# Optimization experiments

Hardware: AMD Instinct MI355X
Metric: run time of the kernel (lower is better)

## Reference

```python
"""Hybrid bidirectional encoder trunk (2 interleaved layers) applied to two request groups with shared weights.

Layer i uses token mixer (i mod 2): mixer 0 is a bidirectional RWKV-7 time mixer, mixer 1 is grouped 2-D Fourier (FNet) mixing followed by a linear map.
Every layer is followed by a gated MLP with a centred depthwise convolution (width 3) over positions.
Pre-RMSNorm before each sub-layer, plain residual adds, one final RMSNorm. 16 learned meta tokens are prepended and dropped from the outputs.

Inputs:  x_prompt (BATCH, SEQ, D_MODEL), x_sample (DEC_BATCH, DEC_SEQ, D_MODEL), plus weights.
Outputs: (y_prompt (BATCH, SEQ, D_MODEL), y_sample (DEC_BATCH, DEC_SEQ, D_MODEL)).
"""
import jax, jax.numpy as jnp
from jax import lax

D_MODEL = 1024
BATCH = 32
SEQ = 2048
DEPTH = 2
DEC_BATCH = 16
DEC_SEQ = 4096

N_META = 16
N_MIXERS = 2
N_RWKV = (DEPTH + 1) // 2
N_FNET = DEPTH // 2
HEAD_SIZE = 64
N_HEADS = D_MODEL // HEAD_SIZE
DECAY_LORA = 64
AAA_LORA = 64
GATE_LORA = 160
N_MU = 6
FNET_GROUPS = 8
FNET_GROUP_DIM = D_MODEL // FNET_GROUPS
D_FF = 2816
CONV_WIDTH = 3
RMS_EPS = 1e-6
GN_EPS = 64e-5


def rmsnorm(x, g):
    xf = x.astype(jnp.float32)
    y = xf * lax.rsqrt(jnp.mean(xf * xf, axis=-1, keepdims=True) + RMS_EPS)
    return (y * g.astype(jnp.float32)).astype(x.dtype)


def split_heads(z):
    return z.reshape(z.shape[:-1] + (N_HEADS, HEAD_SIZE))


def _wkv_step(S, inp):
    r, decay, k, v, avec, b = inp
    sa = jnp.einsum('bhij,bhj->bhi', S, avec)
    S = S * decay[..., None, :] + sa[..., :, None] * b[..., None, :] + v[..., :, None] * k[..., None, :]
    out = jnp.einsum('bhij,bhj->bhi', S, r)
    return S, out


def wkv_scan(r, decay, k, v, avec, b, reverse):
    B, T, H, N = r.shape
    xs = tuple(jnp.moveaxis(z, 1, 0) for z in (r, decay, k, v, avec, b))
    S0 = jnp.zeros((B, H, N, N), jnp.float32)
    _, out = lax.scan(_wkv_step, S0, xs, reverse=reverse)
    return jnp.moveaxis(out, 0, 1)


def rwkv7_time_mix(h, mu, w_rkv, w0, w1, w2, a0, a1, a2, g1, g2, k_k, k_a, r_k, gn_w, gn_b, w_o):
    B, T, D = h.shape
    f32 = jnp.float32
    hp = jnp.pad(h, ((0, 0), (1, 1), (0, 0)))
    xx = 0.5 * (hp[:, :-2] + hp[:, 2:]) - h
    xr, xw, xk, xv, xa, xg = [h + xx * mu[i] for i in range(N_MU)]
    r = xr @ w_rkv[0]
    k = xk @ w_rkv[1]
    v = xv @ w_rkv[2]
    g = jax.nn.sigmoid(xg @ g1) @ g2
    w_lin = w0[:, None, None, :] + jnp.einsum('zbtr,zrd->zbtd', jnp.tanh(jnp.einsum('btd,zdr->zbtr', xw, w1)), w2)
    w_log = -jax.nn.softplus(-w_lin.astype(f32)) - 0.5
    decay = jnp.exp(-jnp.exp(w_log))
    a = jax.nn.sigmoid((a0[:, None, None, :] + jnp.einsum('zbtr,zrd->zbtd', jnp.einsum('btd,zdr->zbtr', xa, a1), a2)).astype(f32))
    rf = split_heads(r.astype(f32))
    vf = split_heads(v.astype(f32))
    kf = k.astype(f32)
    kk = split_heads(kf * k_k.astype(f32))
    kk = kk / jnp.maximum(jnp.sqrt(jnp.sum(kk * kk, axis=-1, keepdims=True)), 1e-12)
    k_dir = split_heads(kf[None] * (1.0 + (a - 1.0) * k_a.astype(f32)))
    b_dir = kk[None] * split_heads(a)
    decay_h = split_heads(decay)
    o_fwd = wkv_scan(rf, decay_h[0], k_dir[0], vf, -kk, b_dir[0], reverse=False)
    o_bwd = wkv_scan(rf, decay_h[1], k_dir[1], vf, -kk, b_dir[1], reverse=True)
    o = o_fwd + o_bwd
    mean = jnp.mean(o, axis=-1, keepdims=True)
    var = jnp.mean(jnp.square(o - mean), axis=-1, keepdims=True)
    o = ((o - mean) * lax.rsqrt(var + GN_EPS)).reshape(B, T, D) * gn_w.astype(f32) + gn_b.astype(f32)
    bonus = jnp.sum(jnp.sum(rf[None] * k_dir * r_k.astype(f32), axis=-1, keepdims=True), axis=0)
    o = o + (bonus * vf).reshape(B, T, D)
    return (o.astype(h.dtype) * g) @ w_o


def fourier_mix(h, w_f):
    B, T, D = h.shape
    hg = h.astype(jnp.float32).reshape(B, T, FNET_GROUPS, FNET_GROUP_DIM)
    f = jnp.fft.fftn(hg, axes=(1, 3), norm='ortho').real
    return f.reshape(B, T, D).astype(h.dtype) @ w_f


def conv_glu_ffn(h, w_in, conv_w, conv_b, w_out):
    u = h @ w_in
    act_in, lin = u[..., :D_FF], u[..., D_FF:]
    p = jnp.pad(act_in, ((0, 0), (1, 1), (0, 0)))
    c = p[:, :-2] * conv_w[0] + p[:, 1:-1] * conv_w[1] + p[:, 2:] * conv_w[2] + conv_b
    return (jax.nn.silu(c) * lin) @ w_out


def trunk(x, meta_tokens, norm_mix, norm_ffn, norm_final,
          rwkv_mu, rwkv_w_rkv, rwkv_w0, rwkv_w1, rwkv_w2, rwkv_a0, rwkv_a1, rwkv_a2,
          rwkv_g1, rwkv_g2, rwkv_k_k, rwkv_k_a, rwkv_r_k, rwkv_gn_w, rwkv_gn_b, rwkv_w_o,
          fnet_w_o, ffn_w_in, ffn_conv_w, ffn_conv_b, ffn_w_out):
    B = x.shape[0]
    meta = jnp.broadcast_to(meta_tokens.astype(x.dtype)[None], (B, N_META, D_MODEL))
    h = jnp.concatenate([meta, x], axis=1)
    for i in range(DEPTH):
        hn = rmsnorm(h, norm_mix[i])
        j = i // N_MIXERS
        if i % N_MIXERS == 0:
            h = h + rwkv7_time_mix(hn, rwkv_mu[j], rwkv_w_rkv[j], rwkv_w0[j], rwkv_w1[j], rwkv_w2[j],
                                   rwkv_a0[j], rwkv_a1[j], rwkv_a2[j], rwkv_g1[j], rwkv_g2[j],
                                   rwkv_k_k[j], rwkv_k_a[j], rwkv_r_k[j], rwkv_gn_w[j], rwkv_gn_b[j], rwkv_w_o[j])
        else:
            h = h + fourier_mix(hn, fnet_w_o[j])
        h = h + conv_glu_ffn(rmsnorm(h, norm_ffn[i]), ffn_w_in[i], ffn_conv_w[i], ffn_conv_b[i], ffn_w_out[i])
    return rmsnorm(h, norm_final)[:, N_META:]


def setup_inputs(seed: int = 0) -> dict:
    key = jax.random.key(seed)
    ks = jax.random.split(key, 32)
    nrm = jax.random.normal
    D = D_MODEL
    return {
        'x_prompt': nrm(ks[0], (BATCH, SEQ, D), jnp.float32),
        'x_sample': nrm(ks[1], (DEC_BATCH, DEC_SEQ, D), jnp.float32),
        'meta_tokens': nrm(ks[2], (N_META, D), jnp.float32),
        'norm_mix': 1.0 + 0.02 * nrm(ks[3], (DEPTH, D), jnp.float32),
        'norm_ffn': 1.0 + 0.02 * nrm(ks[4], (DEPTH, D), jnp.float32),
        'norm_final': 1.0 + 0.02 * nrm(ks[5], (D,), jnp.float32),
        'rwkv_mu': jax.random.uniform(ks[6], (N_RWKV, N_MU, D), jnp.float32),
        'rwkv_w_rkv': nrm(ks[7], (N_RWKV, 3, D, D), jnp.float32) * D ** -0.5,
        'rwkv_w0': jax.random.uniform(ks[8], (N_RWKV, 2, D), jnp.float32, -5.0, 1.0),
        'rwkv_w1': nrm(ks[9], (N_RWKV, 2, D, DECAY_LORA), jnp.float32) * D ** -0.5,
        'rwkv_w2': nrm(ks[10], (N_RWKV, 2, DECAY_LORA, D), jnp.float32) * 0.1 * DECAY_LORA ** -0.5,
        'rwkv_a0': 0.5 * nrm(ks[11], (N_RWKV, 2, D), jnp.float32),
        'rwkv_a1': nrm(ks[12], (N_RWKV, 2, D, AAA_LORA), jnp.float32) * D ** -0.5,
        'rwkv_a2': nrm(ks[13], (N_RWKV, 2, AAA_LORA, D), jnp.float32) * 0.1 * AAA_LORA ** -0.5,
        'rwkv_g1': nrm(ks[14], (N_RWKV, D, GATE_LORA), jnp.float32) * D ** -0.5,
        'rwkv_g2': nrm(ks[15], (N_RWKV, GATE_LORA, D), jnp.float32) * GATE_LORA ** -0.5,
        'rwkv_k_k': 0.85 + 0.02 * nrm(ks[16], (N_RWKV, D), jnp.float32),
        'rwkv_k_a': 1.0 + 0.02 * nrm(ks[17], (N_RWKV, D), jnp.float32),
        'rwkv_r_k': 0.1 * nrm(ks[18], (N_RWKV, N_HEADS, HEAD_SIZE), jnp.float32),
        'rwkv_gn_w': 1.0 + 0.02 * nrm(ks[19], (N_RWKV, D), jnp.float32),
        'rwkv_gn_b': 0.02 * nrm(ks[20], (N_RWKV, D), jnp.float32),
        'rwkv_w_o': nrm(ks[21], (N_RWKV, D, D), jnp.float32) * D ** -0.5,
        'fnet_w_o': nrm(ks[22], (N_FNET, D, D), jnp.float32) * D ** -0.5,
        'ffn_w_in': nrm(ks[23], (DEPTH, D, 2 * D_FF), jnp.float32) * D ** -0.5,
        'ffn_conv_w': nrm(ks[24], (DEPTH, CONV_WIDTH, D_FF), jnp.float32) * CONV_WIDTH ** -0.5,
        'ffn_conv_b': 0.02 * nrm(ks[25], (DEPTH, D_FF), jnp.float32),
        'ffn_w_out': nrm(ks[26], (DEPTH, D_FF, D), jnp.float32) * D_FF ** -0.5,
    }


def reference(x_prompt, x_sample, meta_tokens, norm_mix, norm_ffn, norm_final,
              rwkv_mu, rwkv_w_rkv, rwkv_w0, rwkv_w1, rwkv_w2, rwkv_a0, rwkv_a1, rwkv_a2,
              rwkv_g1, rwkv_g2, rwkv_k_k, rwkv_k_a, rwkv_r_k, rwkv_gn_w, rwkv_gn_b, rwkv_w_o,
              fnet_w_o, ffn_w_in, ffn_conv_w, ffn_conv_b, ffn_w_out):
    y_prompt = trunk(x_prompt, meta_tokens, norm_mix, norm_ffn, norm_final,
                     rwkv_mu, rwkv_w_rkv, rwkv_w0, rwkv_w1, rwkv_w2, rwkv_a0, rwkv_a1, rwkv_a2,
                     rwkv_g1, rwkv_g2, rwkv_k_k, rwkv_k_a, rwkv_r_k, rwkv_gn_w, rwkv_gn_b, rwkv_w_o,
                     fnet_w_o, ffn_w_in, ffn_conv_w, ffn_conv_b, ffn_w_out)
    y_sample = trunk(x_sample, meta_tokens, norm_mix, norm_ffn, norm_final,
                     rwkv_mu, rwkv_w_rkv, rwkv_w0, rwkv_w1, rwkv_w2, rwkv_a0, rwkv_a1, rwkv_a2,
                     rwkv_g1, rwkv_g2, rwkv_k_k, rwkv_k_a, rwkv_r_k, rwkv_gn_w, rwkv_gn_b, rwkv_w_o,
                     fnet_w_o, ffn_w_in, ffn_conv_w, ffn_conv_b, ffn_w_out)
    return (y_prompt, y_sample)
```

## Files before the change

kernel.hip:

```cpp
#include <hip/hip_runtime.h>
#include <hip/hip_cooperative_groups.h>
#include <cstdio>
namespace cg = cooperative_groups;

#ifndef MK_PER_PHASE
#define MK_PER_PHASE 0
#endif

#define LAS __attribute__((address_space(3)))
typedef unsigned short bf16_t;
typedef short bf16x8 __attribute__((ext_vector_type(8)));
typedef float f32x4 __attribute__((ext_vector_type(4)));
typedef unsigned u32x4 __attribute__((ext_vector_type(4)));
typedef unsigned u32x2 __attribute__((ext_vector_type(2)));
typedef float f32x2 __attribute__((ext_vector_type(2)));
typedef const __attribute__((address_space(4))) unsigned* cptr;

constexpr int D = 1024, DFF = 2816, NMETA = 16;
constexpr int RP = 33024;
constexpr int MT = RP / 256;
constexpr size_t SLOT = (size_t)RP * D * 2;
constexpr int NSLOT = 13;
constexpr size_t O_WRKV = NSLOT * SLOT;
constexpr size_t O_G1 = O_WRKV + (size_t)3072 * 1024 * 2;
// ... 264 lines not shown
            for (int b = 0; b < 2; ++b)
#pragma unroll
                for (int m = 0; m < 4; ++m)
#pragma unroll
                    for (int n = 0; n < 2; ++n) acc[a][b][m][n] = (f32x4){0.f, 0.f, 0.f, 0.f};
        cur = nxt; cA = nA; cB = nB; ++ui;
    }
    PG8_WAIT_V(0);
    if (wr == 0) PG8_BAR;
    PG8_BAR;
#undef PG8_SA
#undef PG8_SB
#undef PG8_STAGE
#undef PG8_LDA
#undef PG8_LDB
#undef PG8_MMA
#undef PG8_WAIT_V
#undef PG8_WAIT_L
#undef PG8_BAR
#undef PG8_SCHED
}

__device__ __forceinline__ void tr_job(LAS float* tile, const float* src, int K, int N, unsigned char* dst, int ldk, int koff, int Kpad, int Npad, const float* scale, int& cnt, int stride_start, int G) {
    const int tk = Kpad / 64, tn = Npad / 64, ntile = tk * tn; const int tid = ltid();
    for (int it = 0; it < ntile; ++it, ++cnt) {
        if ((cnt % G) != stride_start) continue;
        const int k0 = (it / tn) * 64, n0 = (it % tn) * 64;
        __syncthreads();
        { const int tx = tid & 63, ty = tid >> 6;
#pragma unroll
            for (int i = 0; i < 8; ++i) { const int kd = k0 + ty + 8 * i, ks = kd - koff, n = n0 + tx; float v = 0.f;
                if (ks >= 0 && ks < K && n < N) { v = src[(size_t)ks * N + n]; if (scale) v *= scale[ks]; }
                tile[(ty + 8 * i) * 65 + tx] = v; } }
        __syncthreads();
        { const int n = tid >> 3, kc = (tid & 7) * 8; u32x4 o;
#pragma unroll
            for (int i = 0; i < 4; ++i) o[i] = pk2(tile[(kc + 2 * i) * 65 + n], tile[(kc + 2 * i + 1) * 65 + n]);
            *(u32x4*)(dst + ((size_t)(n0 + n) * ldk + k0 + kc) * 2) = o; }
    }
}

__device__ __forceinline__ void prep_phase(LAS unsigned char* lds, const Params& p) {
    LAS float* tile = (LAS float*)lds; unsigned char* ws = p.ws; int cnt = 0; const int b = blockIdx.x, G = gridDim.x;
    for (int i = 0; i < 3; ++i) tr_job(tile, p.in[7] + (size_t)i * D * D, D, D, ws + O_WRKV + (size_t)i * D * D * 2, 1024, 0, 1024, 1024, nullptr, cnt, b, G);
    tr_job(tile, p.in[14], D, 160, ws + O_G1, 1024, 0, 1024, 256, nullptr, cnt, b, G);
    tr_job(tile, p.in[9], D, 64, ws + O_W1, 1024, 0, 1024, 64, nullptr, cnt, b, G);
    tr_job(tile, p.in[9] + D * 64, D, 64, ws + O_W1 + (size_t)64 * 1024 * 2, 1024, 0, 1024, 192, nullptr, cnt, b, G);
    tr_job(tile, p.in[12], D, 64, ws + O_A1, 1024, 0, 1024, 64, nullptr, cnt, b, G);
    tr_job(tile, p.in[12] + D * 64, D, 64, ws + O_A1 + (size_t)64 * 1024 * 2, 1024, 0, 1024, 192, nullptr, cnt, b, G);
    for (int z = 0; z < 2; ++z) {
        tr_job(tile, p.in[10] + (size_t)z * 64 * D, 64, D, ws + O_L2 + (size_t)z * 1024 * 256 * 2, 256, z * 64, 256, 1024, nullptr, cnt, b, G);
        tr_job(tile, p.in[13] + (size_t)z * 64 * D, 64, D, ws + O_L2 + (size_t)(2 + z) * 1024 * 256 * 2, 256, (2 + z) * 64, 256, 1024, nullptr, cnt, b, G);
    }
    tr_job(tile, p.in[15], 160, D, ws + O_G2, 256, 0, 256, 1024, nullptr, cnt, b, G);
    tr_job(tile, p.in[21], D, D, ws + O_WO, 1024, 0, 1024, 1024, nullptr, cnt, b, G);
    tr_job(tile, p.in[22], D, D, ws + O_WF, 1024, 0, 1024, 1024, nullptr, cnt, b, G);
    for (int l = 0; l < 2; ++l) {
        tr_job(tile, p.in[23] + (size_t)l * D * 5632, D, 5632, ws + O_WIN + (size_t)l * 5632 * 1024 * 2, 1024, 0, 1024, 5632, p.in[4] + l * D, cnt, b, G);
        tr_job(tile, p.in[26] + (size_t)l * DFF * D, DFF, D, ws + O_WOUT + (size_t)l * 1024 * DFF * 2, DFF, 0, DFF, 1024, nullptr, cnt, b, G);
    }
    const size_t gt = (size_t)blockIdx.x * 512 + ltid(), NT = (size_t)gridDim.x * 512;
    const float* nm1 = p.in[3] + D;
    for (size_t e = gt; e < (size_t)2048 * 128; e += NT) {
        const int rr = (int)(e >> 7), c0 = (int)(e & 127) * 8; const int cs = rr >> 10, ch = rr & 1023; float v[8];
#pragma unroll
        for (int i = 0; i < 8; ++i) { const int c = c0 + i; float val = 0.f;
            if ((c >> 7) == (ch >> 7)) { const int m = ((ch & 127) * (c & 127)) & 127; float sn, cn; sincospif((float)m * (1.f / 64.f), &sn, &cn); val = (cs ? sn : cn) * nm1[c] * 0.08838834764831845f; }
            v[i] = val; }
        u32x4 o; o[0] = pk2(v[0], v[1]); o[1] = pk2(v[2], v[3]); o[2] = pk2(v[4], v[5]); o[3] = pk2(v[6], v[7]);
        *(u32x4*)(ws + O_CHD + e * 16) = o;
    }
    for (int ty = 0; ty < 2; ++ty) {
        const int T = ty ? 4112 : 2064, Tp = ty ? TP_S : TP_P, Mp = ty ? MP_S : MP_P; const int rowv = 2 * Tp / 8;
        unsigned char* dst = ws + (ty ? O_DFTS : O_DFTP); const float isq = rsqrtf((float)T), invT = 2.f / (float)T;
        for (size_t e = gt; e < (size_t)Mp * rowv; e += NT) {
            const int k = (int)(e / rowv), kk0 = (int)(e % rowv) * 8; float v[8];
#pragma unroll
            for (int i = 0; i < 8; ++i) { const int kk = kk0 + i; const int issin = kk >= Tp, t = issin ? kk - Tp : kk; float val = 0.f;
                if (k < T && (issin ? (t >= 1 && t <= T / 2 - 1) : (t <= T / 2))) { const int m = (int)(((long)k * t) % T); float sn, cn; sincospif((float)m * invT, &sn, &cn); val = (issin ? -sn : cn) * isq; }
                v[i] = val; }
            u32x4 o; o[0] = pk2(v[0], v[1]); o[1] = pk2(v[2], v[3]); o[2] = pk2(v[4], v[5]); o[3] = pk2(v[6], v[7]);
            *(u32x4*)(dst + e * 16) = o;
        }
    }
}

__device__ __forceinline__ void ea_load_row(const Params& p, const Ctx& c, int s, int pos, int lane, float (&v)[16]) {
    if (pos < 0 || pos >= c.T) {
#pragma unroll
        for (int i = 0; i < 16; ++i) v[i] = 0.f;
        return; }
    const float* src = pos < NMETA ? p.in[2] + (size_t)pos * D : c.x + ((size_t)s * (c.T - NMETA) + (pos - NMETA)) * D;
#pragma unroll
    for (int j = 0; j < 4; ++j) { const f32x4 t = *(const f32x4*)(src + j * 256 + lane * 4); v[4 * j] = t[0]; v[4 * j + 1] = t[1]; v[4 * j + 2] = t[2]; v[4 * j + 3] = t[3]; }
}
__device__ __forceinline__ void ea_store_row(unsigned char* base, size_t row, int lane, const float (&v)[16]) {
#pragma unroll
    for (int j = 0; j < 4; ++j) { u32x2 o; o[0] = pk2(v[4 * j], v[4 * j + 1]); o[1] = pk2(v[4 * j + 2], v[4 * j + 3]); *(u32x2*)(base + (row * 1024 + j * 256 + lane * 4) * 2) = o; }
}
__device__ __forceinline__ void ea_norm(float (&v)[16], const float (&nw)[16]) {
    float ss = 0.f;
#pragma unroll
    for (int i = 0; i < 16; ++i) ss += v[i] * v[i];
    ss = wave_sum(ss); const float rs = rsqrtf(ss * (1.f / 1024.f) + 1e-6f);
#pragma unroll
    for (int i = 0; i < 16; ++i) v[i] = v[i] * rs * nw[i];
}
__device__ __forceinline__ void phase_mix(const Params& p, const Ctx& c) {
    const int wave = __builtin_amdgcn_readfirstlane(ltid() >> 6), lane = ltid() & 63;
    const int gw = blockIdx.x * 8 + wave, NW = gridDim.x * 8;
    float nw[16];
#pragma unroll
    for (int j = 0; j < 4; ++j) { const f32x4 t = *(const f32x4*)(p.in[3] + j * 256 + lane * 4); nw[4 * j] = t[0]; nw[4 * j + 1] = t[1]; nw[4 * j + 2] = t[2]; nw[4 * j + 3] = t[3]; }
    const int nstrips = c.R / 16, spq = c.T / 16;
    for (int st = gw; st < nstrips; st += NW) {
        const int s = st / spq, pos0 = (st - s * spq) * 16; const size_t row0 = (size_t)st * 16;
        float prev[16], cur[16], nx[16];
        ea_load_row(p, c, s, pos0 - 1, lane, prev); ea_norm(prev, nw);
        ea_load_row(p, c, s, pos0, lane, cur); ea_store_row(slot(p, 0), row0, lane, cur); ea_norm(cur, nw);
        for (int i = 0; i < 16; ++i) {
            ea_load_row(p, c, s, pos0 + i + 1, lane, nx);
            if (i < 15) ea_store_row(slot(p, 0), row0 + i + 1, lane, nx);
            ea_norm(nx, nw);
            float xx[16], o[16];
#pragma unroll
            for (int e = 0; e < 16; ++e) xx[e] = 0.5f * (prev[e] + nx[e]) - cur[e];
            for (int m = 0; m < 6; ++m) {
#pragma unroll
                for (int j = 0; j < 4; ++j) { const f32x4 t = *(const f32x4*)(p.in[6] + m * D + j * 256 + lane * 4);
#pragma unroll
                    for (int e = 0; e < 4; ++e) o[4 * j + e] = cur[4 * j + e] + xx[4 * j + e] * t[e]; }
                ea_store_row(slot(p, 1 + m), row0 + i, lane, o); }
#pragma unroll
            for (int e = 0; e < 16; ++e) { prev[e] = cur[e]; cur[e] = nx[e]; }
        }
    }
}

__device__ __forceinline__ void phase_prescan(const Params& p, const Ctx& c) {
    const int wave = __builtin_amdgcn_readfirstlane(ltid() >> 6), lane = ltid() & 63;
    const int gw = blockIdx.x * 8 + wave, NW = gridDim.x * 8; const int ch0 = lane * 16;
    float kkw[16], kaw[16], rkw[16];
    load16f(p.in[16] + ch0, kkw); load16f(p.in[17] + ch0, kaw); load16f(p.in[18] + ch0, rkw);
    float* bonus = (float*)(p.ws + O_BONUS);
    for (int row = gw; row < c.R; row += NW) {
        const size_t e = (size_t)row * 1024 + ch0;
        float k[16], a0[16], a1[16], r[16];
        load16bf(slot(p, 8), e, k); load16bf(slot(p, 3), e, a0); load16bf(slot(p, 4), e, a1); load16bf(slot(p, 7), e, r);
        float kk[16], n2 = 0.f;
#pragma unroll
        for (int i = 0; i < 16; ++i) { kk[i] = k[i] * kkw[i]; n2 += kk[i] * kk[i]; }
        n2 += __shfl_xor(n2, 1); n2 += __shfl_xor(n2, 2);
        const float inv = 1.f / fmaxf(sqrtf(n2), 1e-12f);
        float bon = 0.f;
#pragma unroll
        for (int i = 0; i < 16; ++i) { kk[i] *= inv; const float kd0 = k[i] * (1.f + (a0[i] - 1.f) * kaw[i]), kd1 = k[i] * (1.f + (a1[i] - 1.f) * kaw[i]);
            bon += r[i] * (kd0 + kd1) * rkw[i]; }
        bon += __shfl_xor(bon, 1); bon += __shfl_xor(bon, 2);
        if ((lane & 3) == 0) bonus[(size_t)row * 16 + (lane >> 2)] = bon;
        store16bf(slot(p, 6), e, kk);
    }
}

__device__ __forceinline__ float half_sum(float x) {
    const unsigned a = __float_as_uint(x); auto r = __builtin_amdgcn_permlane32_swap(a, a, false, false);
    return __uint_as_float(r[0]) + __uint_as_float(r[1]);
}
__device__ __forceinline__ float ldbf(const unsigned char* base, int idx) { return __uint_as_float(((unsigned)((const bf16_t*)base)[idx]) << 16); }
__device__ __forceinline__ float quarter_sum(float x) {
    const unsigned a = __float_as_uint(x); auto r = __builtin_amdgcn_permlane16_swap(a, a, false, false);
    return half_sum(__uint_as_float(r[0]) + __uint_as_float(r[1]));
}
template <int RPL, int JP, int RING>
__device__ __forceinline__ void scan_items(LAS unsigned char* lds, const Params& p, const Ctx& c) {
    constexpr int LR = 64 / JP, NJ = 64 / JP, ROWS = LR * RPL, WPS = 64 / ROWS, NQ = NJ / 4, BQ = RPL == 2 ? 1 : 2, NB = NQ / BQ;
    const int tid = ltid(); const int wave = __builtin_amdgcn_readfirstlane(tid >> 6), lane = tid & 63;
    const int nitem = c.nseq * 32 * WPS; const int lr = lane % LR, jp = lane / LR;
    LAS float* wb = (LAS float*)(lds + wave * 16384);
    LAS float* oring = wb + 1024;
    for (int w = blockIdx.x + gridDim.x * wave; w < nitem; w += gridDim.x * 8) {
        const int q = w / WPS, rq = w % WPS; const int dir = q & 1, hh = (q >> 1) & 15, s = q >> 5;
        const size_t e0 = (size_t)s * c.T * 1024 + hh * 64;
        const unsigned char* Rb = slot(p, 7) + e0 * 2; const unsigned char* Kkb = slot(p, 6) + e0 * 2; const unsigned char* Vb = slot(p, 9) + e0 * 2;
        const unsigned char* Ngb = slot(p, 1 + dir) + e0 * 2; const unsigned char* Bdb = slot(p, 3 + dir) + e0 * 2;
        const unsigned char* Kdb = slot(p, 8) + e0 * 2; unsigned char* Ob = slot(p, 11 + dir) + e0 * 2;
        const float kaj = p.in[17][hh * 64 + lane];
        const int vrow0 = rq * ROWS + lr;
        const int step = dir ? -2048 : 2048; const long ro0 = dir ? (long)(c.T - 1) * 2048 : 0;
        f32x2 S2[RPL][NJ / 2];
#pragma unroll
        for (int a_ = 0; a_ < RPL; ++a_)
#pragma unroll
            for (int j = 0; j < NJ / 2; ++j) S2[a_][j] = (f32x2){0.f, 0.f};
        float xr[RING][5 + RPL];
#define SCAN_LD(dst, tt) do { const int _t = (tt) < c.T ? (tt) : c.T - 1; const long _r = ro0 + (long)_t * step; \
            dst[0] = ldbf(Kkb + _r, lane); dst[1] = ldbf(Ngb + _r, lane); dst[2] = ldbf(Bdb + _r, lane); dst[3] = ldbf(Kdb + _r, lane); dst[4] = ldbf(Rb + _r, lane); \
            _Pragma("unroll") for (int _a = 0; _a < RPL; ++_a) dst[5 + _a] = ldbf(Vb + _r, vrow0 + _a * LR); } while (0)
#define SCAN_RD4(dst, base, jj) do { _Pragma("unroll") for (int _h = 0; _h < BQ; ++_h) { dst[4 * _h] = ((const LAS f32x4*)((base) + 64))[(jj) + _h]; dst[4 * _h + 1] = ((const LAS f32x4*)((base) + 128))[(jj) + _h]; \
            dst[4 * _h + 2] = ((const LAS f32x4*)((base) + 192))[(jj) + _h]; dst[4 * _h + 3] = ((const LAS f32x4*)((base) + 256))[(jj) + _h]; } } while (0)
        float vi[RPL];
        { float x[5 + RPL]; SCAN_LD(x, 0); wb[lane] = x[0]; wb[64 + lane] = x[1]; wb[128 + lane] = x[0] * x[2]; wb[192 + lane] = x[3] * (1.f + (x[2] - 1.f) * kaj); wb[256 + lane] = x[4];
#pragma unroll
          for (int a_ = 0; a_ < RPL; ++a_) vi[a_] = x[5 + a_]; }
#pragma unroll
        for (int k = 1; k < RING; ++k) SCAN_LD(xr[k], k);
        SCAN_LD(xr[0], RING);
        f32x4 kq[NQ];
#pragma unroll
        for (int j = 0; j < NQ; ++j) kq[j] = ((const LAS f32x4*)(wb + jp * NJ))[j];
        int fstart = 0;
        for (int tb = 0; tb < c.T; tb += RING) {
#pragma unroll
            for (int k = 0; k < RING; ++k) {
                const int t = tb + k;
                const LAS float* sb = wb + (k & 1) * 512 + jp * NJ; LAS float* sn = wb + ((k + 1) & 1) * 512;
                f32x4 PQ[2][4 * BQ];
                SCAN_RD4(PQ[0], sb, 0);
                __builtin_amdgcn_sched_barrier(0);
                float sa[RPL];
#pragma unroll
                for (int a_ = 0; a_ < RPL; ++a_) { f32x2 a0 = (f32x2){0.f, 0.f}, a1 = (f32x2){0.f, 0.f};
#pragma unroll
                    for (int j = 0; j < NQ; ++j) { a0 = __builtin_elementwise_fma(S2[a_][2 * j], (f32x2){kq[j][0], kq[j][1]}, a0); a1 = __builtin_elementwise_fma(S2[a_][2 * j + 1], (f32x2){kq[j][2], kq[j][3]}, a1); }
                    sa[a_] = (a0[0] + a0[1]) + (a1[0] + a1[1]); }
                float (&xs)[5 + RPL] = xr[(k + 1) % RING];
                sn[lane] = xs[0]; sn[64 + lane] = xs[1]; sn[128 + lane] = xs[0] * xs[2]; sn[192 + lane] = xs[3] * (1.f + (xs[2] - 1.f) * kaj); sn[256 + lane] = xs[4];
                float vcur[RPL];
#pragma unroll
                for (int a_ = 0; a_ < RPL; ++a_) { vcur[a_] = vi[a_]; vi[a_] = xs[5 + a_]; }
                SCAN_LD(xs, t + 1 + RING);
                f32x2 sa2[RPL], v2[RPL], oa0[RPL], oa1[RPL];
#pragma unroll
                for (int a_ = 0; a_ < RPL; ++a_) { const float sr = -(JP == 2 ? half_sum(sa[a_]) : quarter_sum(sa[a_])); sa2[a_] = (f32x2){sr, sr}; v2[a_] = (f32x2){vcur[a_], vcur[a_]};
                    oa0[a_] = (f32x2){0.f, 0.f}; oa1[a_] = (f32x2){0.f, 0.f}; }
#pragma unroll
                for (int b_ = 0; b_ < NB; ++b_) {
                    if (b_ + 1 < NB) { SCAN_RD4(PQ[(b_ + 1) & 1], sb, BQ * (b_ + 1)); }
                    else {
#pragma unroll
                        for (int j = 0; j < NQ; ++j) kq[j] = ((const LAS f32x4*)(sn + jp * NJ))[j];
                    }
                    __builtin_amdgcn_sched_barrier(0);
#pragma unroll
                    for (int h_ = 0; h_ < BQ; ++h_) { const f32x4 g4 = PQ[b_ & 1][4 * h_], b4 = PQ[b_ & 1][4 * h_ + 1], d4 = PQ[b_ & 1][4 * h_ + 2], r4 = PQ[b_ & 1][4 * h_ + 3]; const int j_ = 2 * (BQ * b_ + h_);
#pragma unroll
                        for (int a_ = 0; a_ < RPL; ++a_) { f32x2 s0 = S2[a_][j_], s1 = S2[a_][j_ + 1];
                            s0 = __builtin_elementwise_fma(s0, (f32x2){g4[0], g4[1]}, s0); s1 = __builtin_elementwise_fma(s1, (f32x2){g4[2], g4[3]}, s1);
                            s0 = __builtin_elementwise_fma(sa2[a_], (f32x2){b4[0], b4[1]}, s0); s1 = __builtin_elementwise_fma(sa2[a_], (f32x2){b4[2], b4[3]}, s1);
                            s0 = __builtin_elementwise_fma(v2[a_], (f32x2){d4[0], d4[1]}, s0); s1 = __builtin_elementwise_fma(v2[a_], (f32x2){d4[2], d4[3]}, s1);
                            S2[a_][j_] = s0; S2[a_][j_ + 1] = s1;
                            oa0[a_] = __builtin_elementwise_fma(s0, (f32x2){r4[0], r4[1]}, oa0[a_]); oa1[a_] = __builtin_elementwise_fma(s1, (f32x2){r4[2], r4[3]}, oa1[a_]); } }
                    __builtin_amdgcn_sched_barrier(0);
                }
#pragma unroll
                for (int a_ = 0; a_ < RPL; ++a_) { const float os_ = (oa0[a_][0] + oa0[a_][1]) + (oa1[a_][0] + oa1[a_][1]); const float ov = JP == 2 ? half_sum(os_) : quarter_sum(os_);
                    if (jp == 0) oring[(t & 63) * ROWS + a_ * LR + lr] = ov; }
            }
            const int tend = tb + RING, nfl = tend - fstart;
            if (nfl == 64 || tend >= c.T) {
                for (int idx = lane; idx < nfl * ROWS; idx += 64) { const int st = idx / ROWS, row = idx % ROWS;
                    ((bf16_t*)(Ob + ro0 + (long)(fstart + st) * step))[rq * ROWS + row] = (bf16_t)(pk2(oring[idx], 0.f) & 0xffffu); }
                fstart = tend;
            }
        }
#undef SCAN_LD
#undef SCAN_RD4
    }
}
__device__ __forceinline__ void phase_scan(LAS unsigned char* lds, const Params& p, const Ctx& c) {
    if (c.g < 2) scan_items<1, 2, 8>(lds, p, c); else scan_items<1, 4, 8>(lds, p, c);
}

__device__ __forceinline__ void phase_postscan(const Params& p, const Ctx& c) {
    const int wave = __builtin_amdgcn_readfirstlane(ltid() >> 6), lane = ltid() & 63;
    const int gw = blockIdx.x * 8 + wave, NW = gridDim.x * 8; const int ch0 = lane * 16;
    float gw_[16], gb_[16]; load16f(p.in[19] + ch0, gw_); load16f(p.in[20] + ch0, gb_);
    const float* bonus = (const float*)(p.ws + O_BONUS);
    for (int row = gw; row < c.R; row += NW) {
        const size_t e = (size_t)row * 1024 + ch0;
        float of[16], ob[16], v[16], g[16];
        load16bf(slot(p, 11), e, of); load16bf(slot(p, 12), e, ob); load16bf(slot(p, 9), e, v); load16bf(slot(p, 5), e, g);
        float sum = 0.f;
#pragma unroll
        for (int i = 0; i < 16; ++i) { of[i] += ob[i]; sum += of[i]; }
        sum += __shfl_xor(sum, 1); sum += __shfl_xor(sum, 2); const float mean = sum * (1.f / 64.f);
        float var = 0.f;
#pragma unroll
        for (int i = 0; i < 16; ++i) { of[i] -= mean; var += of[i] * of[i]; }
        var += __shfl_xor(var, 1); var += __shfl_xor(var, 2); const float rs = rsqrtf(var * (1.f / 64.f) + 64e-5f);
        const float bon = bonus[(size_t)row * 16 + (lane >> 2)];
#pragma unroll
        for (int i = 0; i < 16; ++i) of[i] = (of[i] * rs * gw_[i] + gb_[i] + bon * v[i]) * g[i];
        store16bf(slot(p, 1), e, of);
    }
}

__device__ __forceinline__ void phase_glu(const Params& p, const Ctx& c, int layer) {
    const size_t gt = (size_t)blockIdx.x * 512 + ltid(), NT = (size_t)gridDim.x * 512;
    const unsigned char* U = slot(p, 1); unsigned char* Aout = slot(p, 7);
    const float* cw = p.in[24] + (size_t)layer * 3 * DFF; const float* cb = p.in[25] + (size_t)layer * DFF;
    const size_t nitem = (size_t)(c.R / 16) * 352;
    for (size_t it = gt; it < nitem; it += NT) {
        const int strip = (int)(it / 352), cc = (int)(it % 352) * 8; const int row0 = strip * 16, pos0 = row0 % c.T;
        float w0[8], w1[8], w2[8], bb[8];
#pragma unroll
        for (int h = 0; h < 2; ++h) { const f32x4 a = *(const f32x4*)(cw + cc + 4 * h), b = *(const f32x4*)(cw + DFF + cc + 4 * h), d = *(const f32x4*)(cw + 2 * DFF + cc + 4 * h), e = *(const f32x4*)(cb + cc + 4 * h);
#pragma unroll
            for (int i = 0; i < 4; ++i) { w0[4 * h + i] = a[i]; w1[4 * h + i] = b[i]; w2[4 * h + i] = d[i]; bb[4 * h + i] = e[i]; } }
        const unsigned char* ur = U + (size_t)row0 * 5632 * 2 + cc * 2;
        const u32x4 z = (u32x4){0u, 0u, 0u, 0u};
        u32x4 pm = pos0 > 0 ? *(const u32x4*)(ur - 5632 * 2) : z, pc = *(const u32x4*)ur;
#pragma unroll 4
        for (int i = 0; i < 16; ++i) {
            const u32x4 pp = (pos0 + i < c.T - 1) ? *(const u32x4*)(ur + 5632 * 2) : z;
            const u32x4 ln = *(const u32x4*)(ur + DFF * 2);
            u32x4 o;
#pragma unroll
            for (int e = 0; e < 4; ++e) {
                const float c0 = bflo(pm[e]) * w0[2 * e] + bflo(pc[e]) * w1[2 * e] + bflo(pp[e]) * w2[2 * e] + bb[2 * e];
                const float c1 = bfhi(pm[e]) * w0[2 * e + 1] + bfhi(pc[e]) * w1[2 * e + 1] + bfhi(pp[e]) * w2[2 * e + 1] + bb[2 * e + 1];
                o[e] = pk2(c0 * sigmoidf_(c0) * bflo(ln[e]), c1 * sigmoidf_(c1) * bfhi(ln[e])); }
            *(u32x4*)(Aout + ((size_t)(row0 + i) * DFF + cc) * 2) = o;
            pm = pc; pc = pp; ur += 5632 * 2;
        }
    }
}

__device__ __forceinline__ void phase_final(const Params& p, const Ctx& c) {
    const int wave = __builtin_amdgcn_readfirstlane(ltid() >> 6), lane = ltid() & 63;
    const int gw = blockIdx.x * 8 + wave, NW = gridDim.x * 8; const int ch0 = lane * 16;
    float nf[16]; load16f(p.in[5] + ch0, nf);
    const int To = c.T - NMETA, nrow = c.nseq * To;
    for (int q = gw; q < nrow; q += NW) {
        const int s = q / To, po = q - s * To; const size_t row = (size_t)s * c.T + NMETA + po;
        float h[16]; load16bf(slot(p, 0), row * 1024 + ch0, h);
        float ss = 0.f;
#pragma unroll
        for (int i = 0; i < 16; ++i) ss += h[i] * h[i];
        ss = wave_sum(ss); const float rs = rsqrtf(ss * (1.f / 1024.f) + 1e-6f);
        float* dst = c.y + (size_t)q * 1024 + ch0;
#pragma unroll
        for (int j = 0; j < 4; ++j) { f32x4 o; o[0] = h[4 * j] * rs * nf[4 * j]; o[1] = h[4 * j + 1] * rs * nf[4 * j + 1]; o[2] = h[4 * j + 2] * rs * nf[4 * j + 2]; o[3] = h[4 * j + 3] * rs * nf[4 * j + 3]; ((f32x4*)dst)[j] = o; }
    }
}


#define XB_TMO      128
#define XB_XCNT(j)  (256  + 64 * (j))
#define XB_XSUB(j)  (1280 + 64 * (j))
#define XB_XGEN(j)  (2304 + 64 * (j))
#define XB_TOP      3328
#define XB_TOPGEN   3392
#define XCD_BAR_WORDS 3456
#define XB_SPIN_CAP (1u << 18)
__device__ __forceinline__ unsigned xb_ld(unsigned* p)              { return __hip_atomic_load(p, __ATOMIC_RELAXED, __HIP_MEMORY_SCOPE_AGENT); }
__device__ __forceinline__ unsigned xb_add(unsigned* p, unsigned v) { return __hip_atomic_fetch_add(p, v, __ATOMIC_RELAXED, __HIP_MEMORY_SCOPE_AGENT); }
__device__ __forceinline__ unsigned xb_xcc_id() { return (unsigned)__builtin_amdgcn_s_getreg((3 << 11) | 20) & 0xFu; }
#define XB_SPIN(cond, bar) do { unsigned _sp = 0; while (cond) { __builtin_amdgcn_s_sleep(1); \
    if ((++_sp & 255u) == 0u) { if (xb_ld(&(bar)[XB_TMO])) break; if (_sp > XB_SPIN_CAP) { atomicAdd(&(bar)[XB_TMO], 1u); break; } } } } while (0)
struct XcdBarrier { unsigned* bar; unsigned x; volatile LAS unsigned* st; };
__device__ __forceinline__ XcdBarrier xcd_barrier_post(unsigned* bar, volatile LAS unsigned* st) {
    XcdBarrier b; b.bar = bar; b.x = xb_xcc_id(); b.st = st;
    if (threadIdx.x == 0) (void)xb_add(&bar[XB_XCNT(b.x)], 1u);
    return b;
}
__device__ __forceinline__ void xcd_barrier_complete(unsigned* bar, unsigned x, unsigned& nloc, unsigned& nx) {
    const unsigned G = gridDim.x * gridDim.y * gridDim.z;
    unsigned sum, cnt, mine, sp = 0u;
    for (;;) {
        sum = 0u; cnt = 0u; mine = 0u;
#pragma unroll
        for (unsigned j = 0; j < 16; ++j) { const unsigned c = xb_ld(&bar[XB_XCNT(j)]); sum += c; cnt += (c > 0u) ? 1u : 0u; mine = (j == x) ? c : mine; }
        if (sum == G) break;
        __builtin_amdgcn_s_sleep(1);
        if ((++sp & 255u) == 0u) { if (xb_ld(&bar[XB_TMO])) break; if (sp > XB_SPIN_CAP) { atomicAdd(&bar[XB_TMO], 1u); break; } }
    }
    nloc = mine > 0u ? mine : 1u; nx = cnt > 0u ? cnt : 1u;
}
__device__ __forceinline__ void xcd_barrier(const XcdBarrier& b) {
    asm volatile("s_waitcnt vmcnt(0)" ::: "memory");
    __syncthreads();
    if (threadIdx.x == 0) {
        unsigned* bar = b.bar;
        __builtin_amdgcn_s_waitcnt(0);
        unsigned nloc = b.st[0], nx = b.st[1];
        if (nloc == 0u) { xcd_barrier_complete(bar, b.x, nloc, nx); b.st[0] = nloc; b.st[1] = nx; }
        const unsigned old = xb_add(&bar[XB_XSUB(b.x)], 1u);
        const unsigned gen = old / nloc;
        if (old + 1u == (gen + 1u) * nloc) {
            __builtin_amdgcn_fence(__ATOMIC_RELEASE, "agent");
            asm volatile("s_waitcnt vmcnt(0)" ::: "memory");
            const unsigned og = xb_add(&bar[XB_TOP], 1u);
            const unsigned tg = og / nx;
            if (og + 1u == (tg + 1u) * nx) xb_add(&bar[XB_TOPGEN], 1u);
            else XB_SPIN(xb_ld(&bar[XB_TOPGEN]) == tg, bar);
            __builtin_amdgcn_fence(__ATOMIC_ACQUIRE, "agent");
            xb_add(&bar[XB_XGEN(b.x)], 1u);
            asm volatile("s_waitcnt vmcnt(0)" ::: "memory");
        } else {
            XB_SPIN(xb_ld(&bar[XB_XGEN(b.x)]) == gen, bar);
            __builtin_amdgcn_fence(__ATOMIC_ACQUIRE, "agent");
            asm volatile("s_waitcnt vmcnt(0)" ::: "memory");
        }
    }
    __syncthreads();
}

constexpr int NSUB = 20, NPHASE = 1 + 4 * NSUB;

__device__ __forceinline__ void phase_rstd(const Params& p, int which) {
    const float* part = (const float*)(p.ws + O_SS) + (size_t)which * 16 * RP; float* rs = (float*)(p.ws + O_RSTD) + (size_t)which * RP;
    for (int r = blockIdx.x * 512 + ltid(); r < RP; r += gridDim.x * 512) rs[r] = rstd16(part, r);
}

__device__ __forceinline__ void phase_fold(const Params& p, const Ctx& c) {
    const int tid = ltid(); const int wave = __builtin_amdgcn_readfirstlane(tid >> 6), lane = tid & 63;
    const int gw = blockIdx.x * 8 + wave, NW = gridDim.x * 8; const int ch0 = lane * 16;
    const float* part = (const float*)(p.ws + O_SS) + (size_t)16 * RP;
// ... 112 lines not shown
```

Measured before the change: 18.00 ms.

## Precompute scan operands in prescan and load them as 16-byte vectors

```diff
diff --git a/kernel.hip b/kernel.hip
--- a/kernel.hip
+++ b/kernel.hip
@@ -440,13 +440,14 @@
         for (int i = 0; i < 16; ++i) { kk[i] = k[i] * kkw[i]; n2 += kk[i] * kk[i]; }
         n2 += __shfl_xor(n2, 1); n2 += __shfl_xor(n2, 2);
         const float inv = 1.f / fmaxf(sqrtf(n2), 1e-12f);
-        float bon = 0.f;
-#pragma unroll
-        for (int i = 0; i < 16; ++i) { kk[i] *= inv; const float kd0 = k[i] * (1.f + (a0[i] - 1.f) * kaw[i]), kd1 = k[i] * (1.f + (a1[i] - 1.f) * kaw[i]);
-            bon += r[i] * (kd0 + kd1) * rkw[i]; }
+        float kd0[16], kd1[16], bon = 0.f;
+#pragma unroll
+        for (int i = 0; i < 16; ++i) { kk[i] *= inv; kd0[i] = k[i] * (1.f + (a0[i] - 1.f) * kaw[i]); kd1[i] = k[i] * (1.f + (a1[i] - 1.f) * kaw[i]);
+            bon += r[i] * (kd0[i] + kd1[i]) * rkw[i]; a0[i] *= kk[i]; a1[i] *= kk[i]; }
         bon += __shfl_xor(bon, 1); bon += __shfl_xor(bon, 2);
         if ((lane & 3) == 0) bonus[(size_t)row * 16 + (lane >> 2)] = bon;
-        store16bf(slot(p, 6), e, kk);
+        store16bf(slot(p, 8), e, kk); store16bf(slot(p, 3), e, a0); store16bf(slot(p, 4), e, a1);
+        store16bf(slot(p, 6), e, kd0); store16bf(slot(p, 10), e, kd1);
     }
 }
 
@@ -469,10 +470,11 @@
     for (int w = blockIdx.x + gridDim.x * wave; w < nitem; w += gridDim.x * 8) {
         const int q = w / WPS, rq = w % WPS; const int dir = q & 1, hh = (q >> 1) & 15, s = q >> 5;
         const size_t e0 = (size_t)s * c.T * 1024 + hh * 64;
-        const unsigned char* Rb = slot(p, 7) + e0 * 2; const unsigned char* Kkb = slot(p, 6) + e0 * 2; const unsigned char* Vb = slot(p, 9) + e0 * 2;
+        const unsigned char* Rb = slot(p, 7) + e0 * 2; const unsigned char* Kkb = slot(p, 8) + e0 * 2; const unsigned char* Vb = slot(p, 9) + e0 * 2;
         const unsigned char* Ngb = slot(p, 1 + dir) + e0 * 2; const unsigned char* Bdb = slot(p, 3 + dir) + e0 * 2;
-        const unsigned char* Kdb = slot(p, 8) + e0 * 2; unsigned char* Ob = slot(p, 11 + dir) + e0 * 2;
-        const float kaj = p.in[17][hh * 64 + lane];
+        const unsigned char* Kdb = slot(p, dir ? 10 : 6) + e0 * 2; unsigned char* Ob = slot(p, 11 + dir) + e0 * 2;
+        const int vec = lane >> 3, chunk = lane & 7;
+        const unsigned char* lb = (vec == 0 ? Kkb : vec == 1 ? Ngb : vec == 2 ? Bdb : vec == 3 ? Kdb : vec == 4 ? Rb : Vb) + chunk * 16;
         const int vrow0 = rq * ROWS + lr;
         const int step = dir ? -2048 : 2048; const long ro0 = dir ? (long)(c.T - 1) * 2048 : 0;
         f32x2 S2[RPL][NJ / 2];
@@ -480,22 +482,22 @@
         for (int a_ = 0; a_ < RPL; ++a_)
 #pragma unroll
             for (int j = 0; j < NJ / 2; ++j) S2[a_][j] = (f32x2){0.f, 0.f};
-        float xr[RING][5 + RPL];
-#define SCAN_LD(dst, tt) do { const int _t = (tt) < c.T ? (tt) : c.T - 1; const long _r = ro0 + (long)_t * step; \
-            dst[0] = ldbf(Kkb + _r, lane); dst[1] = ldbf(Ngb + _r, lane); dst[2] = ldbf(Bdb + _r, lane); dst[3] = ldbf(Kdb + _r, lane); dst[4] = ldbf(Rb + _r, lane); \
-            _Pragma("unroll") for (int _a = 0; _a < RPL; ++_a) dst[5 + _a] = ldbf(Vb + _r, vrow0 + _a * LR); } while (0)
+        u32x4 xr[RING];
+#define SCAN_LD(dst, tt) do { const int _t = (tt) < c.T ? (tt) : c.T - 1; const long _r = ro0 + (long)_t * step; dst = *(const u32x4*)(lb + _r); } while (0)
+#define SCAN_PARK(x, buf) do { if (vec < 6) { f32x4 _lo, _hi; _lo[0] = bflo(x[0]); _lo[1] = bfhi(x[0]); _lo[2] = bflo(x[1]); _lo[3] = bfhi(x[1]); _hi[0] = bflo(x[2]); _hi[1] = bfhi(x[2]); _hi[2] = bflo(x[3]); _hi[3] = bfhi(x[3]); \
+            LAS f32x4* _d = (LAS f32x4*)((buf) + vec * 64 + chunk * 8); _d[0] = _lo; _d[1] = _hi; } } while (0)
 #define SCAN_RD4(dst, base, jj) do { _Pragma("unroll") for (int _h = 0; _h < BQ; ++_h) { dst[4 * _h] = ((const LAS f32x4*)((base) + 64))[(jj) + _h]; dst[4 * _h + 1] = ((const LAS f32x4*)((base) + 128))[(jj) + _h]; \
             dst[4 * _h + 2] = ((const LAS f32x4*)((base) + 192))[(jj) + _h]; dst[4 * _h + 3] = ((const LAS f32x4*)((base) + 256))[(jj) + _h]; } } while (0)
         float vi[RPL];
-        { float x[5 + RPL]; SCAN_LD(x, 0); wb[lane] = x[0]; wb[64 + lane] = x[1]; wb[128 + lane] = x[0] * x[2]; wb[192 + lane] = x[3] * (1.f + (x[2] - 1.f) * kaj); wb[256 + lane] = x[4];
-#pragma unroll
-          for (int a_ = 0; a_ < RPL; ++a_) vi[a_] = x[5 + a_]; }
+        { u32x4 x; SCAN_LD(x, 0); SCAN_PARK(x, wb); }
 #pragma unroll
         for (int k = 1; k < RING; ++k) SCAN_LD(xr[k], k);
         SCAN_LD(xr[0], RING);
         f32x4 kq[NQ];
 #pragma unroll
         for (int j = 0; j < NQ; ++j) kq[j] = ((const LAS f32x4*)(wb + jp * NJ))[j];
+#pragma unroll
+        for (int a_ = 0; a_ < RPL; ++a_) vi[a_] = wb[320 + vrow0 + a_ * LR];
         int fstart = 0;
         for (int tb = 0; tb < c.T; tb += RING) {
 #pragma unroll
@@ -511,11 +513,11 @@
 #pragma unroll
                     for (int j = 0; j < NQ; ++j) { a0 = __builtin_elementwise_fma(S2[a_][2 * j], (f32x2){kq[j][0], kq[j][1]}, a0); a1 = __builtin_elementwise_fma(S2[a_][2 * j + 1], (f32x2){kq[j][2], kq[j][3]}, a1); }
                     sa[a_] = (a0[0] + a0[1]) + (a1[0] + a1[1]); }
-                float (&xs)[5 + RPL] = xr[(k + 1) % RING];
-                sn[lane] = xs[0]; sn[64 + lane] = xs[1]; sn[128 + lane] = xs[0] * xs[2]; sn[192 + lane] = xs[3] * (1.f + (xs[2] - 1.f) * kaj); sn[256 + lane] = xs[4];
+                u32x4& xs = xr[(k + 1) % RING];
+                SCAN_PARK(xs, sn);
                 float vcur[RPL];
 #pragma unroll
-                for (int a_ = 0; a_ < RPL; ++a_) { vcur[a_] = vi[a_]; vi[a_] = xs[5 + a_]; }
+                for (int a_ = 0; a_ < RPL; ++a_) vcur[a_] = vi[a_];
                 SCAN_LD(xs, t + 1 + RING);
                 f32x2 sa2[RPL], v2[RPL], oa0[RPL], oa1[RPL];
 #pragma unroll
@@ -527,6 +529,8 @@
                     else {
 #pragma unroll
                         for (int j = 0; j < NQ; ++j) kq[j] = ((const LAS f32x4*)(sn + jp * NJ))[j];
+#pragma unroll
+                        for (int a_ = 0; a_ < RPL; ++a_) vi[a_] = sn[320 + vrow0 + a_ * LR];
                     }
                     __builtin_amdgcn_sched_barrier(0);
 #pragma unroll
@@ -552,6 +556,7 @@
             }
         }
 #undef SCAN_LD
+#undef SCAN_PARK
 #undef SCAN_RD4
     }
 }
```

Measured after the change: 17.92 ms. No clear change (-0.5%).
